# Kernel tuning notes

Measured on AMD Instinct MI355X. Metric: run time of the kernel, lower is better.

## Reference

```python
import math
import jax, jax.numpy as jnp
from jax import lax

D_MODEL = 1024
BATCH = 8
SEQ = 8192
DEPTH = 2

GRID_W = 64
CTX_LEN = 256
MIX_WIDTH = D_MODEL
F_WIDTH = D_MODEL // 4
F_GROUPS = 4
F_GROUP_DIM = F_WIDTH // F_GROUPS
ATT_WIDTH = D_MODEL // 2
ATT_HEADS = 4
V_DIM = ATT_WIDTH // ATT_HEADS
QK_DIM = V_DIM // 2
ATT_SCALE = QK_DIM ** -0.5
Q_BLOCK = 128
ROPE_HALF = QK_DIM // 2
ROPE_FREQS = ROPE_HALF // 2
ROPE_BASE = 10000.0
LRU_WIDTH = D_MODEL // 4
LRU_BLOCKS = 4
LRU_BLOCK_DIM = LRU_WIDTH // LRU_BLOCKS
LRU_C = 8.0
CONV_W = 4
CONV_LEFT = (CONV_W - 1) // 2
Q_OFF = F_WIDTH
K_OFF = Q_OFF + ATT_HEADS * 2 * QK_DIM
V_OFF = K_OFF + ATT_HEADS * 2 * QK_DIM
Y_OFF = V_OFF + ATT_WIDTH
R_OFF = Y_OFF + LRU_WIDTH
IN_WIDTH = R_OFF + LRU_WIDTH
N_GROUPS = 4
EXPERTS_PER_GROUP = 8
N_EXPERTS = N_GROUPS * EXPERTS_PER_GROUP
TOP_K = 2
D_EXPERT = D_MODEL // 2
MOE_BLOCK = 256
N_MOD = 6
EPS = 1e-6


def _rms(x, g):
    xf = x.astype(jnp.float32)
    y = xf * lax.rsqrt(jnp.mean(xf * xf, axis=-1, keepdims=True) + EPS)
    return (y * g.astype(jnp.float32)).astype(x.dtype)


def _modulation(cond, w, b):
    m = jax.nn.silu(cond) @ w + b
    return [m[:, None, i * D_MODEL:(i + 1) * D_MODEL] for i in range(N_MOD)]


def _adaln(x, g, shift, scale):
    return _rms(x, g) * (1 + scale) + shift


def _fourier_mix(u):
    B, T, _ = u.shape
    z = u.astype(jnp.float32).reshape(B, T, F_GROUPS, F_GROUP_DIM)
    y = jnp.fft.fft2(z, axes=(1, 3), norm='ortho').real
    return y.reshape(B, T, F_WIDTH).astype(u.dtype)


def _rope_axis(x, ang):
    cos = jnp.cos(ang)[None, :, None, None, :]
    sin = jnp.sin(ang)[None, :, None, None, :]
    x1, x2 = x[..., :ROPE_FREQS], x[..., ROPE_FREQS:]
    return jnp.concatenate([x1 * cos - x2 * sin, x2 * cos + x1 * sin], axis=-1)


def _rope2d(x, ang_row, ang_col):
    y = jnp.concatenate([_rope_axis(x[..., :ROPE_HALF], ang_row),
                         _rope_axis(x[..., ROPE_HALF:], ang_col)], axis=-1)
    return y.astype(x.dtype)


def _diff_attend(q, k, v, lam):
    s = jnp.einsum('bqhmd,bkhmd->bhmqk', q, k).astype(jnp.float32) * ATT_SCALE
    p = jax.nn.softmax(s, axis=-1)
    a = p[:, :, 0] - lam * p[:, :, 1]
    return jnp.einsum('bhqk,bkhd->bqhd', a.astype(v.dtype), v)


def _diff_head_out(o, subln_g, lam_init):
    B, T = o.shape[0], o.shape[1]
    return (_rms(o, subln_g) * (1 - lam_init)).reshape(B, T, ATT_WIDTH)


def _dwconv_centred(x, w, b):
    T = x.shape[1]
    xp = jnp.pad(x, ((0, 0), (CONV_LEFT, CONV_W - 1 - CONV_LEFT), (0, 0)))
    out = b
    for k in range(CONV_W):
        out = out + xp[:, k:k + T] * w[k]
    return out


def _rglru_coeffs(xr, w_a, b_a, w_x, b_x, lam):
    B, T, _ = xr.shape
    xg = xr.reshape(B, T, LRU_BLOCKS, LRU_BLOCK_DIM)
    r = jax.nn.sigmoid(jnp.einsum('btgi,gio->btgo', xg, w_a).reshape(B, T, LRU_WIDTH) + b_a)
    i = jax.nn.sigmoid(jnp.einsum('btgi,gio->btgo', xg, w_x).reshape(B, T, LRU_WIDTH) + b_x)
    log_a = -LRU_C * r.astype(jnp.float32) * jax.nn.softplus(-lam.astype(jnp.float32))
    a = jnp.exp(log_a)
    bt = jnp.sqrt(-jnp.expm1(2.0 * log_a)) * (i * xr).astype(jnp.float32)
    return a, bt


def _scan_combine(left, right):
    a_l, b_l = left
    a_r, b_r = right
    return a_l * a_r, a_r * b_l + b_r


def _linear_scan(a, b, h0, reverse):
    if h0 is not None:
        idx = -1 if reverse else 0
        b = b.at[:, idx].add(a[:, idx] * h0)
    _, h = lax.associative_scan(_scan_combine, (a, b), reverse=reverse, axis=1)
    return h


def _mixer(hx, hc, p, lam_init, need_ctx):
    B, S, _ = hx.shape
    ux = hx @ p['w_in']
    uc = hc @ p['w_in']

    def split_qkv(u):
        T = u.shape[1]
        q = _rms(u[..., Q_OFF:K_OFF].reshape(B, T, ATT_HEADS, 2, QK_DIM), p['q_norm_g'])
        k = _rms(u[..., K_OFF:V_OFF].reshape(B, T, ATT_HEADS, 2, QK_DIM), p['k_norm_g'])
        v = u[..., V_OFF:Y_OFF].reshape(B, T, ATT_HEADS, V_DIM)
        return q, k, v

    qx, kx, vx = split_qkv(ux)
    qc, kc, vc = split_qkv(uc)
    rows_n = S // GRID_W
    row = jnp.repeat(jnp.arange(rows_n, dtype=jnp.float32), GRID_W)
    col = jnp.tile(jnp.arange(GRID_W, dtype=jnp.float32), rows_n)
    freqs = ROPE_BASE ** (-jnp.arange(ROPE_FREQS, dtype=jnp.float32) / ROPE_FREQS)
    ang_r = row[:, None] * freqs
    ang_c = col[:, None] * freqs
    qx = _rope2d(qx, ang_r, ang_c)
    kx = _rope2d(kx, ang_r, ang_c)
    lam = (jnp.exp(jnp.sum(p['lq1'] * p['lk1']).astype(jnp.float32))
           - jnp.exp(jnp.sum(p['lq2'] * p['lk2']).astype(jnp.float32)) + lam_init)
    k_all = jnp.concatenate([kc, kx], axis=1)
    v_all = jnp.concatenate([vc, vx], axis=1)
    nb = S // Q_BLOCK
    qb = qx.reshape(B, nb, Q_BLOCK, ATT_HEADS, 2, QK_DIM).transpose(1, 0, 2, 3, 4, 5)
    ob = lax.map(lambda qq: _diff_attend(qq, k_all, v_all, lam), qb)
    att_x = _diff_head_out(ob.transpose(1, 0, 2, 3, 4).reshape(B, S, ATT_HEADS, V_DIM),
                           p['subln_g'], lam_init)

    def coeffs(xr, d):
        return _rglru_coeffs(xr, p['gate_a_w'][d], p['gate_a_b'][d], p['gate_x_w'][d],
                             p['gate_x_b'][d], p['lru_lambda'][d])

    xr_c = _dwconv_centred(uc[..., R_OFF:], p['conv_w'], p['conv_b'])
    xr_x = _dwconv_centred(ux[..., R_OFF:], p['conv_w'], p['conv_b'])
    a, bt = coeffs(xr_c, 0)
    hc_f = _linear_scan(a, bt, None, False)
    a, bt = coeffs(xr_c, 1)
    hc_b = _linear_scan(a, bt, None, True)
    a, bt = coeffs(xr_x, 0)
    hx_f = _linear_scan(a, bt, hc_f[:, -1], False)
    a, bt = coeffs(xr_x, 1)
    hx_b = _linear_scan(a, bt, hc_b[:, 0], True)
    rec_x = (jax.nn.gelu(ux[..., Y_OFF:R_OFF]).astype(jnp.float32) * (hx_f + hx_b)).astype(hx.dtype)

    y_x = jnp.concatenate([_fourier_mix(ux[..., :F_WIDTH]), att_x, rec_x], axis=-1) @ p['w_out']
    if not need_ctx:
        return y_x, None
    att_c = _diff_head_out(_diff_attend(qc, kc, vc, lam), p['subln_g'], lam_init)
    rec_c = (jax.nn.gelu(uc[..., Y_OFF:R_OFF]).astype(jnp.float32) * (hc_f + hc_b)).astype(hc.dtype)
    y_c = jnp.concatenate([_fourier_mix(uc[..., :F_WIDTH]), att_c, rec_c], axis=-1) @ p['w_out']
    return y_x, y_c


def _hier_moe(xt, w_group, b_group, w_router, b_router, w1, w3, w2):
    N, D = xt.shape
    gp = jax.nn.softmax((xt @ w_group).astype(jnp.float32) + b_group, axis=-1)
    g_idx = jnp.argmax(gp, axis=-1).astype(jnp.int32)
    p_g = jnp.take_along_axis(gp, g_idx[:, None], axis=1)
    el = (xt @ w_router).astype(jnp.float32) + b_router
    cols = g_idx[:, None] * EXPERTS_PER_GROUP + jnp.arange(EXPERTS_PER_GROUP, dtype=jnp.int32)[None]
    el_g = jnp.take_along_axis(el, cols, axis=1)
    top_v, top_i = lax.top_k(el_g, TOP_K)
    wts = jax.nn.softmax(top_v, axis=-1) * p_g
    eid = g_idx[:, None] * EXPERTS_PER_GROUP + top_i.astype(jnp.int32)

    A = N * TOP_K
    eid_f = eid.reshape(A)
    tok_f = jnp.repeat(jnp.arange(N, dtype=jnp.int32), TOP_K)
    w_f = wts.reshape(A)
    order = jnp.argsort(eid_f)
    se, st, sw = eid_f[order], tok_f[order], w_f[order]
    counts = jnp.zeros((N_EXPERTS,), jnp.int32).at[eid_f].add(1)
    starts = jnp.cumsum(counts) - counts
    padded = (counts + MOE_BLOCK - 1) // MOE_BLOCK * MOE_BLOCK
    pends = jnp.cumsum(padded)
    pstarts = pends - padded
    dest = pstarts[se] + jnp.arange(A, dtype=jnp.int32) - starts[se]
    n_blocks = -(-A // MOE_BLOCK) + N_EXPERTS
    P = n_blocks * MOE_BLOCK
    slot_tok = jnp.full((P,), N, jnp.int32).at[dest].set(st)
    slot_w = jnp.zeros((P,), jnp.float32).at[dest].set(sw)
    block_exp = jnp.minimum(jnp.searchsorted(pends, jnp.arange(n_blocks, dtype=jnp.int32) * MOE_BLOCK,
                                             side='right'), N_EXPERTS - 1).astype(jnp.int32)
    xpad = jnp.concatenate([xt, jnp.zeros((1, D), xt.dtype)], axis=0)

    def body(acc, blk):
        e, toks, ws = blk
        xb = xpad[toks]
        hb = jax.nn.silu(xb @ w1[e]) * (xb @ w3[e])
        yb = (hb @ w2[e]) * ws[:, None].astype(xb.dtype)
        return acc.at[toks].add(yb), None

    acc, _ = lax.scan(body, jnp.zeros((N + 1, D), xt.dtype),
                      (block_exp, slot_tok.reshape(n_blocks, MOE_BLOCK), slot_w.reshape(n_blocks, MOE_BLOCK)))
    return acc[:N]


def setup_inputs(seed: int = 0) -> dict:
    key = jax.random.key(seed)
    ks = jax.random.split(key, 32)
    L, D = DEPTH, D_MODEL

    def nrm(k, shape, s):
        return jax.random.normal(k, shape, jnp.float32) * s

    u = jax.random.uniform(ks[22], (L, 2, LRU_WIDTH), jnp.float32, minval=0.9, maxval=0.999)
    s_lru = u ** (1.0 / LRU_C)
    return {
        'x': nrm(ks[0], (BATCH, SEQ, D), 1.0),
        'c': nrm(ks[1], (BATCH, D), 1.0),
        'ctx': nrm(ks[2], (BATCH, CTX_LEN, D), 1.0),
        'c_ctx': nrm(ks[3], (D,), 1.0),
        'w_mod': nrm(ks[4], (L, D, N_MOD * D), 0.5 * D ** -0.5),
        'b_mod': nrm(ks[5], (L, N_MOD * D), 0.01),
        'norm1_g': 1.0 + nrm(ks[6], (L, D), 0.02),
        'norm2_g': 1.0 + nrm(ks[7], (L, D), 0.02),
        'w_in': nrm(ks[8], (L, D, IN_WIDTH), D ** -0.5),
        'q_norm_g': 1.0 + nrm(ks[9], (L, QK_DIM), 0.02),
        'k_norm_g': 1.0 + nrm(ks[10], (L, QK_DIM), 0.02),
        'lambda_q1': nrm(ks[11], (L, QK_DIM), 0.1),
        'lambda_k1': nrm(ks[12], (L, QK_DIM), 0.1),
        'lambda_q2': nrm(ks[13], (L, QK_DIM), 0.1),
        'lambda_k2': nrm(ks[14], (L, QK_DIM), 0.1),
        'subln_g': 1.0 + nrm(ks[15], (L, V_DIM), 0.02),
        'conv_w': nrm(ks[16], (L, CONV_W, LRU_WIDTH), CONV_W ** -0.5),
        'conv_b': nrm(ks[17], (L, LRU_WIDTH), 0.01),
        'gate_a_w': nrm(ks[18], (L, 2, LRU_BLOCKS, LRU_BLOCK_DIM, LRU_BLOCK_DIM), LRU_BLOCK_DIM ** -0.5),
        'gate_a_b': nrm(ks[19], (L, 2, LRU_WIDTH), 0.01),
        'gate_x_w': nrm(ks[20], (L, 2, LRU_BLOCKS, LRU_BLOCK_DIM, LRU_BLOCK_DIM), LRU_BLOCK_DIM ** -0.5),
        'gate_x_b': nrm(ks[21], (L, 2, LRU_WIDTH), 0.01),
        'lru_lambda': jnp.log(s_lru) - jnp.log1p(-s_lru),
        'w_out': nrm(ks[23], (L, MIX_WIDTH, D), MIX_WIDTH ** -0.5),
        'w_group': nrm(ks[24], (L, D, N_GROUPS), D ** -0.5),
        'b_group': nrm(ks[25], (L, N_GROUPS), 0.01),
# ... rest of the reference not shown
```

## Files before the change

### kernel.hip

```cpp
#include <hip/hip_runtime.h>
#include <hip/hip_cooperative_groups.h>
#include <cstdio>
namespace cg = cooperative_groups;

typedef _Float16 half_t;
typedef _Float16 h8 __attribute__((ext_vector_type(8)));
typedef _Float16 h4 __attribute__((ext_vector_type(4)));
typedef __fp16 fp16x2 __attribute__((ext_vector_type(2)));
typedef unsigned u4 __attribute__((ext_vector_type(4)));
typedef float f4 __attribute__((ext_vector_type(4)));
typedef float f16v __attribute__((ext_vector_type(16)));
#define DI __device__ __forceinline__
__device__ __forceinline__ int tid_opaque() { int t = threadIdx.x; asm volatile("" : "+v"(t)); return t; }
#define TIDX tid_opaque()

constexpr int D = 1024, NB_ = 8, SEQ = 8192, CL = 256;
constexpr int TC = NB_ * CL;
constexpr int TX = NB_ * SEQ;
constexpr int TA = TC + TX;
constexpr int KV = CL + SEQ;
constexpr int NIN = 2560;
constexpr int LCAP = 2 * TA;
constexpr float EPS = 1e-6f;

struct Params {
  const float *x, *c, *ctx, *c_ctx, *w_mod, *b_mod, *norm1_g, *norm2_g, *w_in, *q_norm_g, *k_norm_g, *lq1, *lk1, *lq2, *lk2,
      *subln_g, *conv_w, *conv_b, *gate_a_w, *gate_a_b, *gate_x_w, *gate_x_b, *lru_lambda, *w_out, *w_group, *b_group,
      *w_router, *b_router, *w1, *w3, *w2;
  float* out; char* ws;
  half_t *WtIn, *WtOut, *Wt1, *Wt3, *Wt2;
  float* mod; float2* rope; float2* tw; half_t *DA, *DB, *DC; float* consts; int* cnt; int* qctr; float* tokW; int* list;
  float* xcbuf; half_t* WrH;
  half_t *hx, *mix, *q, *kall, *vT, *QF, *gy, *rr; float2* lsum; float* lcar; half_t* GA; half_t *H, *yA;
};


constexpr size_t al256(size_t x) { return (x + 255) & ~(size_t)255; }
constexpr size_t O_WtIn = 0;
constexpr size_t O_WtOut = O_WtIn + al256((size_t)2 * NIN * 1024 * 2);
constexpr size_t O_Wt1 = O_WtOut + al256((size_t)2 * 1024 * 1024 * 2);
constexpr size_t O_Wt3 = O_Wt1 + al256((size_t)64 * 524288 * 2);
constexpr size_t O_Wt2 = O_Wt3 + al256((size_t)64 * 524288 * 2);
constexpr size_t O_mod = O_Wt2 + al256((size_t)64 * 524288 * 2);
constexpr size_t O_rope = O_mod + al256((size_t)2 * 9 * 6144 * 4);
constexpr size_t O_tw = O_rope + al256(128 * 16 * 8);
constexpr size_t O_DA = O_tw + al256(8192 * 8);
constexpr size_t O_DB = O_DA + al256(16384 * 2);
constexpr size_t O_DC = O_DB + al256(32768 * 2);
constexpr size_t O_consts = O_DC + al256(131072 * 2);
constexpr size_t O_cnt = O_consts + 256;
constexpr size_t O_qctr = O_cnt + 256;
constexpr size_t O_bar = O_qctr + 256;
constexpr size_t O_tokW = O_bar + 256;
constexpr size_t O_list = O_tokW + al256((size_t)2 * TA * 4);
constexpr size_t O_xcbuf = O_list + al256((size_t)32 * LCAP * 4);
constexpr size_t O_WrT = O_xcbuf + al256((size_t)TC * D * 4);
constexpr size_t O_hx = O_WrT + al256((size_t)2 * 2 * 48 * 1024 * 2);
constexpr size_t O_mix = O_hx + al256((size_t)TA * D * 2);
constexpr size_t O_regB = O_mix + al256((size_t)TA * D * 2);
constexpr size_t O_q = O_regB;
constexpr size_t O_kall = O_q + al256((size_t)TA * 512 * 2);
constexpr size_t O_vT = O_kall + al256((size_t)NB_ * KV * 512 * 2);
constexpr size_t O_QF = O_vT + al256((size_t)NB_ * 4 * 128 * KV * 2);
constexpr size_t O_gy = O_QF + al256((size_t)TA * 512 * 2);
constexpr size_t O_rr = O_gy + al256((size_t)TA * 256 * 2);
constexpr size_t O_lsum = O_rr + al256((size_t)TA * 256 * 2);
constexpr size_t O_lcar = O_lsum + al256((size_t)16 * 132 * 256 * 8);
constexpr size_t O_GA = O_lcar + al256((size_t)16 * 132 * 256 * 4);
constexpr size_t O_mixer_end = O_GA + al256((size_t)NB_ * 64 * 256 * 256 * 2);
constexpr size_t O_H = O_regB;
constexpr size_t O_yA = O_H + al256((size_t)(2 * TA + 32 * 256) * 512 * 2);
constexpr size_t O_moe_end = O_yA + al256((size_t)2 * TA * D * 2);
constexpr size_t WS_NEED = O_mixer_end > O_moe_end ? O_mixer_end : O_moe_end;
DI void bind_ws(Params& P) {
  char* w = P.ws;
  P.WtIn = (half_t*)(w + O_WtIn); P.WtOut = (half_t*)(w + O_WtOut); P.Wt1 = (half_t*)(w + O_Wt1); P.Wt3 = (half_t*)(w + O_Wt3); P.Wt2 = (half_t*)(w + O_Wt2);
  P.mod = (float*)(w + O_mod); P.rope = (float2*)(w + O_rope); P.tw = (float2*)(w + O_tw); P.DA = (half_t*)(w + O_DA); P.DB = (half_t*)(w + O_DB); P.DC = (half_t*)(w + O_DC);
  P.consts = (float*)(w + O_consts); P.cnt = (int*)(w + O_cnt); P.qctr = (int*)(w + O_qctr); P.tokW = (float*)(w + O_tokW); P.list = (int*)(w + O_list);
  P.xcbuf = (float*)(w + O_xcbuf); P.WrH = (half_t*)(w + O_WrT); P.hx = (half_t*)(w + O_hx); P.mix = (half_t*)(w + O_mix);
  P.q = (half_t*)(w + O_q); P.kall = (half_t*)(w + O_kall); P.vT = (half_t*)(w + O_vT); P.QF = (half_t*)(w + O_QF); P.gy = (half_t*)(w + O_gy); P.rr = (half_t*)(w + O_rr);
  P.lsum = (float2*)(w + O_lsum); P.lcar = (float*)(w + O_lcar); P.GA = (half_t*)(w + O_GA); P.H = (half_t*)(w + O_H); P.yA = (half_t*)(w + O_yA);
}
DI float shx(float v, int o) { int ln = TIDX & 63; return __builtin_bit_cast(float, __builtin_amdgcn_ds_bpermute((ln ^ o) << 2, __builtin_bit_cast(int, v))); }
DI float shi(float v, int idx) { return __builtin_bit_cast(float, __builtin_amdgcn_ds_bpermute(idx << 2, __builtin_bit_cast(int, v))); }
DI float wave_sum(float v) {
#pragma unroll
  for (int o = 32; o; o >>= 1) v += shx(v, o);
  return v;
}
DI void glds16(const void* g, void* l) {
  __builtin_amdgcn_global_load_lds((const unsigned*)g, (unsigned*)l, 16, 0, 0);
}
DI void wait_vm0() { asm volatile("s_waitcnt vmcnt(0)" ::: "memory"); }
DI f4 mfma16(h8 a, h8 b, f4 c) { return __builtin_amdgcn_mfma_f32_16x16x32_f16(a, b, c, 0, 0, 0); }
DI f16v mfma32(h8 a, h8 b, f16v c) { return __builtin_amdgcn_mfma_f32_32x32x16_f16(a, b, c, 0, 0, 0); }
DI unsigned pk2(float a, float b) { fp16x2 r = __builtin_amdgcn_cvt_pkrtz(a, b); return __builtin_bit_cast(unsigned, r); }
DI float sigmoidf_(float x) { return 1.f / (1.f + __expf(-x)); }
DI float gelu_tanh(float x) {
  float u = 0.7978845608028654f * (x + 0.044715f * x * x * x);
  float e = __expf(2.f * u);
  float t = 1.f - 2.f / (e + 1.f);
  return 0.5f * x * (1.f + t);
}
DI int row_mod(int r) { return r < TC ? 8 : ((r - TC) >> 13); }

DI void transpose_tile4(const float* src, int lds_, half_t* dst, int ldd, float* tile) {
  const int tid = TIDX;
  {
    const int k0 = tid >> 6, c4 = tid & 63;
    const float* sp = src + (size_t)k0 * lds_ + c4 * 4;
    float* tp = tile + (c4 >> 4) * 4352 + k0 * 68 + (c4 & 15) * 4;
#pragma unroll
    for (int i = 0; i < 16; i++) *(float4*)(tp + i * 4 * 68) = *(const float4*)(sp + (size_t)i * 4 * lds_);
  }
  __syncthreads();
#pragma unroll
  for (int i = 0; i < 8; i++) {
    int idx = i * 256 + tid, j = idx >> 9, r = idx & 511, kc = r >> 6, n = r & 63;
    const float* t = tile + j * 4352 + kc * 8 * 68 + n;
    h8 o;
#pragma unroll
    for (int u = 0; u < 8; u++) o[u] = (half_t)t[u * 68];
    *(h8*)(dst + (size_t)(j * 64 + n) * ldd + kc * 8) = o;
  }
  __syncthreads();
}

DI void phase0(const Params& P, char* smem) {
  float* tile = (float*)smem;
  const int tid = TIDX;
  constexpr int NT = 6528, NF = 128, NM = 192, NX = 6;
// ... 205 lines not shown
#pragma unroll 4
    for (int kk = 0; kk < 32; kk++) {
      const int k0 = kk * 32;
      float x[8], g[8], s1[8], s0[8];
      *(float4*)&x[0] = *(const float4*)(xm + k0); *(float4*)&x[4] = *(const float4*)(xm + k0 + 4);
      *(float4*)&g[0] = *(const float4*)(gam + fq * 8 + k0); *(float4*)&g[4] = *(const float4*)(gam + fq * 8 + k0 + 4);
      *(float4*)&s1[0] = *(const float4*)(sc + k0); *(float4*)&s1[4] = *(const float4*)(sc + k0 + 4);
      *(float4*)&s0[0] = *(const float4*)(sh + k0); *(float4*)&s0[4] = *(const float4*)(sh + k0 + 4);
      h8 hi, lo;
#pragma unroll
      for (int i = 0; i < 8; i++) {
        float v = x[i] * rstd * g[i] * (1.f + s1[i]) + s0[i];
        hi[i] = (half_t)v; lo[i] = (half_t)(v - (float)hi[i]);
      }
      *(h8*)(hxo + k0) = hi;
#pragma unroll
      for (int n3 = 0; n3 < 3; n3++) {
        h8 bh = *(const h8*)(Whi + (size_t)(n3 * 16 + fr) * 1024 + k0 + fq * 8);
        h8 bl = *(const h8*)(Wlo + (size_t)(n3 * 16 + fr) * 1024 + k0 + fq * 8);
        acc[n3] = mfma16(hi, bh, acc[n3]); acc[n3] = mfma16(lo, bh, acc[n3]); acc[n3] = mfma16(hi, bl, acc[n3]);
      }
    }
    __builtin_amdgcn_wave_barrier();
#pragma unroll
    for (int n3 = 0; n3 < 3; n3++)
#pragma unroll
      for (int j = 0; j < 4; j++) lg[(fq * 4 + j) * 48 + n3 * 16 + fr] = acc[n3][j];
    __builtin_amdgcn_wave_barrier();
    if (lane < 16) {
      const int r = r0 + lane;
      const float* L = lg + lane * 48;
      float gl[4]; int gi = 0;
#pragma unroll
      for (int j = 0; j < 4; j++) gl[j] = L[j] + P.b_group[l * 4 + j];
      float gm = gl[0];
#pragma unroll
      for (int j = 1; j < 4; j++) if (gl[j] > gm) { gm = gl[j]; gi = j; }
      float gs = 0.f;
#pragma unroll
      for (int j = 0; j < 4; j++) gs += expf(gl[j] - gm);
      const float pg = 1.f / gs;
      float el[8];
#pragma unroll
      for (int j = 0; j < 8; j++) el[j] = L[4 + gi * 8 + j] + P.b_router[l * 32 + gi * 8 + j];
      int i0 = 0; float v0 = el[0];
#pragma unroll
      for (int j = 1; j < 8; j++) if (el[j] > v0) { v0 = el[j]; i0 = j; }
      int i1 = -1; float v1 = -3.0e38f;
#pragma unroll
      for (int j = 0; j < 8; j++) if (j != i0 && el[j] > v1) { v1 = el[j]; i1 = j; }
      const float ex = expf(v1 - v0);
      const float w0 = pg / (1.f + ex), w1 = pg * ex / (1.f + ex);
      const int e0 = gi * 8 + i0, e1 = gi * 8 + i1;
      int p0 = atomicAdd(&P.cnt[l * 32 + e0], 1); P.list[(size_t)e0 * LCAP + p0] = 2 * r;
      int p1 = atomicAdd(&P.cnt[l * 32 + e1], 1); P.list[(size_t)e1 * LCAP + p1] = 2 * r + 1;
      P.tokW[2 * r] = w0; P.tokW[2 * r + 1] = w1;
    }
    __builtin_amdgcn_wave_barrier();
  }
}

DI h8 lds128(unsigned a) { h8 r; asm volatile("ds_read_b128 %0, %1" : "=v"(r) : "v"(a)); return r; }
DI void tie(h8& x) { asm volatile("" : "+v"(x)); }
DI unsigned lds_addr(const void* p) { return (unsigned)(size_t)p; }
#define WAIT_LGKM(n) asm volatile("s_waitcnt lgkmcnt(" #n ")" ::: "memory")
DI void raw_barrier() { asm volatile("" ::: "memory"); __builtin_amdgcn_s_barrier(); asm volatile("" ::: "memory"); }
DI void slot_rc(int i, int& row, int& coff) { int s = i * 256 + TIDX; row = s >> 3; coff = ((s & 7) ^ ((row >> 1) & 7)) * 8; }

template <class AF, class BF>
DI void gemm_prologue(AF aptr, BF bptr, int nk, char* smem) {
  const int tid = TIDX;
#pragma unroll
  for (int st = 0; st < 2; st++) {
    if (st < nk) {
      char* d = smem + st * 49152 + tid * 16;
#pragma unroll
      for (int i = 0; i < 8; i++) glds16(aptr(i) + st * 64, d + i * 4096);
#pragma unroll
      for (int i = 0; i < 4; i++) glds16(bptr(i) + st * 64, d + 32768 + i * 4096);
    }
  }
}
template <bool PRE = false, class AF, class BF>
DI void gemm256(AF aptr, BF bptr, int nk, char* smem, f4 (&acc)[8][4]) {
  const int tid = TIDX, lane = tid & 63, wave = tid >> 6, fr = lane & 15, fq = lane >> 4, wr = wave >> 1, wc = wave & 1;
#pragma unroll
  for (int m = 0; m < 8; m++)
#pragma unroll
    for (int n = 0; n < 4; n++) acc[m][n] = (f4){0.f, 0.f, 0.f, 0.f};
  auto issue = [&](int kt, int st) {
    char* d = smem + st * 49152 + tid * 16;
#pragma unroll
    for (int i = 0; i < 8; i++) glds16(aptr(i) + kt * 64, d + i * 4096);
#pragma unroll
    for (int i = 0; i < 4; i++) glds16(bptr(i) + kt * 64, d + 32768 + i * 4096);
  };
  const unsigned sw = (unsigned)((fq ^ (fr >> 1)) << 4);
  const unsigned offA = (wr * 128 + fr) * 128 + sw, offB = 32768 + (wc * 64 + fr) * 128 + sw;
  const unsigned sbase = lds_addr(smem);
  if (!PRE) { issue(0, 0); if (nk > 1) issue(1, 1); }
  int st = 0;
#pragma unroll 1
  for (int kt = 0; kt < nk; kt++) {
    if (kt + 1 < nk) asm volatile("s_waitcnt vmcnt(12)" ::: "memory"); else wait_vm0();
    raw_barrier();
    if (kt + 2 < nk) issue(kt + 2, st == 0 ? 2 : st - 1);
    const unsigned base = sbase + st * 49152;
    st = st == 2 ? 0 : st + 1;
    h8 a0[8], b0[4], a1[8], b1[4];
// ... 148 lines not shown
            float ss = 0.f;
#pragma unroll
            for (int n = 0; n < 4; n++) ss += acc[m][n][j] * acc[m][n][j];
            ss = dpp_row_sum(ss);
            const float rstd = rsqrtf(ss * (1.f / 64.f) + EPS);
            float o[4];
#pragma unroll
            for (int n = 0; n < 4; n++) o[n] = acc[m][n][j] * rstd * gg[n];
            if (!isctx) {
              const float2 cr = rr2[mh], cc = rcl[(mm * 16 + fq * 4 + j) * 16 + fr];
              float a0 = o[0] * cr.x - o[1] * cr.y, a1 = o[1] * cr.x + o[0] * cr.y;
              float a2 = o[2] * cc.x - o[3] * cc.y, a3 = o[3] * cc.x + o[2] * cc.y;
              o[0] = a0; o[1] = a1; o[2] = a2; o[3] = a3;
            }
#pragma unroll
            for (int n = 0; n < 4; n++) stage_put(stg, mm, n, j, fr, fq, o[n]);
          }
        }
        stage_flush(stg, mh, [&](int r) { return base + (size_t)r * 512; }, noscale);
      }
    } else {
      const int head = nt - 12;
#pragma unroll
      for (int m = 0; m < 8; m++)
#pragma unroll
        for (int n = 0; n < 4; n++) {
          h4 o; o[0] = (half_t)acc[m][n][0]; o[1] = (half_t)acc[m][n][1]; o[2] = (half_t)acc[m][n][2]; o[3] = (half_t)acc[m][n][3];
          int d = wc * 64 + n * 16 + fr;
          asm volatile("" : "+v"(d) :: "memory");
          *(h4*)(P.vT + ((size_t)(b * 4 + head) * 128 + d) * KV + pos0 + m * 16 + fq * 4) = o;
        }
    }
    mt = mt2; nt = nt2; it = it2; have = have2; a0 = a1; b0 = b1;
  }
}

DI void gemm_out_phase(const Params& P, int l, char* smem) {
  const int tid = TIDX, lane = tid & 63, wave = tid >> 6, fr = lane & 15, fq = lane >> 4, wr = wave >> 1, wc = wave & 1;
  const half_t* Wt = P.WtOut + (size_t)l * 1048576;
  const int mt0 = l == 0 ? 0 : TC / 256;
  const int sc = slot_col(), srow = tid >> 3;
#pragma unroll 1
  for (int it = 0;; it++) {
    int mt, nt;
    if (!xcd_tile(it, 264 - mt0, 8, mt, nt)) break;
    mt += mt0;
    if (mt >= 264) continue;
    asm volatile("" : "+s"(mt), "+s"(nt));
    f4 acc[8][4];
    {
      const half_t* a0 = P.mix + (size_t)(mt * 256 + srow) * D + sc; const half_t* b0 = Wt + (size_t)(nt * 128 + srow) * D + sc;
      gemm256([&](int i) { return a0 + (size_t)i * 32 * D; }, [&](int i) { return b0 + (size_t)i * 32 * D; }, 16, smem, acc);
    }
    const int r0 = mt * 256 + wr * 128;
    const int n = row_mod(r0);
    const float* g1 = P.mod + (size_t)(l * 9 + n) * 6144 + 2 * 1024;
    const float* res; float* dst;
    if (r0 < TC) { res = P.ctx + (size_t)r0 * D; dst = P.xcbuf + (size_t)r0 * D; }
    else { dst = P.out + (size_t)(r0 - TC) * D; res = l == 0 ? P.x + (size_t)(r0 - TC) * D : dst; }
#pragma unroll
    for (int m = 0; m < 8; m++) {
      int rb = m * 16 + fq * 4;
      asm volatile("" : "+v"(rb) :: "memory");
#pragma unroll
      for (int nn = 0; nn < 4; nn++) {
        const int c = nt * 128 + wc * 64 + nn * 16 + fr; const float g = g1[c];
#pragma unroll
        for (int j = 0; j < 4; j++) { size_t o = (size_t)(rb + j) * D + c; dst[o] = res[o] + g * acc[m][nn][j]; }
      }
    }
  }
}

DI void moe_prefix(const Params& P, int l, int* tb) {
  __syncthreads();
  if (TIDX == 0) { int s = 0; for (int e = 0; e < 32; e++) { tb[e] = s; s += (P.cnt[l * 32 + e] + 255) >> 8; } tb[32] = s; }
  __syncthreads();
}
DI void moe_e1_phase(const Params& P, int l, char* smem, int* tb) {
  const int tid = TIDX;
  moe_prefix(P, l, tb);
  const int sc = slot_col(), srow = tid >> 3;
  const int MT = tb[32];
  auto setup = [&](int rt, int nt, int (&tok)[8], const half_t*& w1, const half_t*& w3) {
    int e = 0;
    while (tb[e + 1] <= rt) e++;
    const int rl = rt - tb[e], cnt = P.cnt[l * 32 + e];
    const int* lst = P.list + (size_t)e * LCAP;
    w1 = P.Wt1 + ((size_t)(l * 32 + e) * 512 + nt * 64) * 1024 + sc;
    w3 = P.Wt3 + ((size_t)(l * 32 + e) * 512 + nt * 64) * 1024 + sc;
#pragma unroll
    for (int i = 0; i < 8; i++) tok[i] = lst[min(rl * 256 + i * 32 + srow, cnt - 1)] >> 1;
  };
  int it = 0, rt, nt;
  bool have = next_tile(it, MT, 8, rt, nt);
  int tok[8]; const half_t* w1 = nullptr; const half_t* w3 = nullptr;
  if (have) {
    asm volatile("" : "+s"(rt), "+s"(nt));
    setup(rt, nt, tok, w1, w3);
    gemm_prologue([&](int i) { return P.hx + (size_t)tok[i] * D + sc; }, [&](int i) { return ((i & 1) ? w3 : w1) + (size_t)((i >> 1) * 32 + srow) * 1024; }, 16, smem);
  }
#pragma unroll 1
  while (have) {
    f4 acc[8][4];
    gemm256<true>([&](int i) { return P.hx + (size_t)tok[i] * D + sc; },
                  [&](int i) { return ((i & 1) ? w3 : w1) + (size_t)((i >> 1) * 32 + srow) * 1024; }, 16, smem, acc);
    int it2 = it + 1, rt2, nt2;
    const bool have2 = next_tile(it2, MT, 8, rt2, nt2);
    int tok2[8]; const half_t* w1n = w1; const half_t* w3n = w3;
#pragma unroll
    for (int i = 0; i < 8; i++) tok2[i] = tok[i];
    if (have2) {
      asm volatile("" : "+s"(rt2), "+s"(nt2));
      setup(rt2, nt2, tok2, w1n, w3n);
      gemm_prologue([&](int i) { return P.hx + (size_t)tok2[i] * D + sc; }, [&](int i) { return ((i & 1) ? w3n : w1n) + (size_t)((i >> 1) * 32 + srow) * 1024; }, 16, smem);
    }
    {
      const int tid2 = TIDX, lane2 = tid2 & 63, wave2 = tid2 >> 6, fr2 = lane2 & 15, fq2 = lane2 >> 4, wr2 = wave2 >> 1, wc2 = wave2 & 1;
      char* stg = smem + 98304 + wave2 * 12288;
      half_t* Hd = P.H + ((size_t)rt * 256 + wr2 * 128) * 512 + nt * 64 + wc2 * 32;
#pragma unroll
      for (int h = 0; h < 2; h++) {
#pragma unroll
        for (int ml = 0; ml < 4; ml++)
#pragma unroll
          for (int n = 0; n < 2; n++)
#pragma unroll
            for (int j = 0; j < 4; j++) {
              float a1 = acc[h * 4 + ml][n][j], a3 = acc[h * 4 + ml][n + 2][j];
              *(half_t*)(stg + (ml * 16 + fq2 * 4 + j) * 80 + (n * 16 + fr2) * 2) = (half_t)(a1 * sigmoidf_(a1) * a3);
            }
        __builtin_amdgcn_wave_barrier();
#pragma unroll
        for (int i = 0; i < 4; i++) {
          const int c = i * 64 + lane2, row = c >> 2, c16 = c & 3;
          h8 v = *(const h8*)(stg + row * 80 + c16 * 16);
          *(h8*)(Hd + (size_t)(h * 64 + row) * 512 + c16 * 8) = v;
        }
        __builtin_amdgcn_wave_barrier();
      }
    }
    rt = rt2; nt = nt2; it = it2; have = have2; w1 = w1n; w3 = w3n;
#pragma unroll
    for (int i = 0; i < 8; i++) tok[i] = tok2[i];
  }
}
DI void moe_e2_phase(const Params& P, int l, char* smem, int* tb) {
  const int tid = TIDX;
  moe_prefix(P, l, tb);
  const int sc = slot_col(), srow = tid >> 3;
  const int MT = tb[32];
  auto ptrs = [&](int rt, int nt, const half_t*& a0, const half_t*& b0) {
    int e = 0;
    while (tb[e + 1] <= rt) e++;
    a0 = P.H + ((size_t)rt * 256 + srow) * 512 + sc;
    b0 = P.Wt2 + ((size_t)(l * 32 + e) * 1024 + nt * 128 + srow) * 512 + sc;
  };
  int it = 0, rt, nt;
  bool have = next_tile(it, MT, 8, rt, nt);
  const half_t* a0 = nullptr; const half_t* b0 = nullptr;
  if (have) {
    asm volatile("" : "+s"(rt), "+s"(nt));
    ptrs(rt, nt, a0, b0);
    gemm_prologue([&](int i) { return a0 + (size_t)i * 32 * 512; }, [&](int i) { return b0 + (size_t)i * 32 * 512; }, 8, smem);
  }
#pragma unroll 1
  while (have) {
    f4 acc[8][4];
    gemm256<true>([&](int i) { return a0 + (size_t)i * 32 * 512; }, [&](int i) { return b0 + (size_t)i * 32 * 512; }, 8, smem, acc);
    const int tid2 = TIDX, lane2 = tid2 & 63, wave2 = tid2 >> 6, wr2 = wave2 >> 1, wc2 = wave2 & 1;
    int e = 0;
    while (tb[e + 1] <= rt) e++;
    const int rl = rt - tb[e], cnt = P.cnt[l * 32 + e];
    const int* lst = P.list + (size_t)e * LCAP;
    int aa[2][8]; float ww[2][8];
#pragma unroll
    for (int h = 0; h < 2; h++)
#pragma unroll
      for (int i = 0; i < 8; i++) {
        const int idx = rl * 256 + wr2 * 128 + h * 64 + ((i * 64 + lane2) >> 3);
        aa[h][i] = idx < cnt ? lst[idx] : -1;
      }
#pragma unroll
    for (int h = 0; h < 2; h++)
#pragma unroll
      for (int i = 0; i < 8; i++) ww[h][i] = aa[h][i] >= 0 ? P.tokW[aa[h][i]] : 0.f;
#pragma unroll
    for (int h = 0; h < 2; h++)
#pragma unroll
      for (int i = 0; i < 8; i++) asm volatile("" : "+v"(ww[h][i]), "+v"(aa[h][i]));
    int it2 = it + 1, rt2, nt2;
    const bool have2 = next_tile(it2, MT, 8, rt2, nt2);
    const half_t* a1 = a0; const half_t* b1 = b0;
    if (have2) {
      asm volatile("" : "+s"(rt2), "+s"(nt2));
      ptrs(rt2, nt2, a1, b1);
      gemm_prologue([&](int i) { return a1 + (size_t)i * 32 * 512; }, [&](int i) { return b1 + (size_t)i * 32 * 512; }, 8, smem);
    }
    {
      char* stg = smem + 98304 + wave2 * 12288;
      const int fr2 = lane2 & 15, fq2 = lane2 >> 4;
#pragma unroll
      for (int h = 0; h < 2; h++) {
#pragma unroll
        for (int ml = 0; ml < 4; ml++)
#pragma unroll
          for (int n = 0; n < 4; n++)
#pragma unroll
            for (int j = 0; j < 4; j++) stage_put(stg, ml, n, j, fr2, fq2, acc[h * 4 + ml][n][j]);
        __builtin_amdgcn_wave_barrier();
#pragma unroll
        for (int i = 0; i < 8; i++) {
          const int c = i * 64 + lane2, row = c >> 3, c16 = c & 7;
          h8 v = *(const h8*)(stg + row * 144 + c16 * 16);
          if (aa[h][i] >= 0) {
            const float w = ww[h][i];
#pragma unroll
            for (int u = 0; u < 8; u++) v[u] = (half_t)(w * (float)v[u]);
            *(h8*)(P.yA + (size_t)aa[h][i] * D + nt * 128 + wc2 * 64 + c16 * 8) = v;
          }
        }
        __builtin_amdgcn_wave_barrier();
      }
    }
    rt = rt2; nt = nt2; it = it2; have = have2; a0 = a1; b0 = b1;
  }
}

DI int swap23(int x) { return (x & ~12) | ((x & 4) << 1) | ((x & 8) >> 1); }
DI void attn_item(const Params& P, int l, int b, int head, int row0, int nkeys, char* smem) {
  const int tid = TIDX, lane = tid & 63, wave = tid >> 6, ql = lane & 31, hh = lane >> 5;
  const float lam = P.consts[l * 4 + 0], negc = -P.consts[l * 4 + 1], lam_init = P.consts[l * 4 + 2];
  const int myrow = row0 + wave * 32 + ql;
  h8 qf[2][4];
  {
    const half_t* qp = P.q + (size_t)myrow * 512 + head * 128 + hh * 8;
#pragma unroll
    for (int m = 0; m < 2; m++)
#pragma unroll
      for (int s = 0; s < 4; s++) { qf[m][s] = *(const h8*)(qp + m * 64 + s * 16); }
#pragma unroll
    for (int m = 0; m < 2; m++)
#pragma unroll
      for (int s = 0; s < 4; s++) tie(qf[m][s]);
  }
  f16v o0[4], o1[4];
#pragma unroll
  for (int dt = 0; dt < 4; dt++)
#pragma unroll
    for (int i = 0; i < 16; i++) { o0[dt][i] = 0.f; o1[dt][i] = 0.f; }
  float ls0 = 0.f, ls1 = 0.f;
  const half_t* kp[4]; const half_t* vp[4];
  {
    const half_t* kbase = P.kall + (size_t)b * KV * 512 + head * 128;
    const half_t* vbase = P.vT + (size_t)(b * 4 + head) * 128 * KV;
#pragma unroll
    for (int i = 0; i < 4; i++) {
      int s = i * 256 + tid;
      int row = s >> 4, c = (s & 15) ^ (row & 15); kp[i] = kbase + (size_t)row * 512 + c * 8;
      int vr = s >> 3, vc = (s & 7) ^ ((vr >> 1) & 7); vp[i] = vbase + (size_t)vr * KV + vc * 8;
    }
  }
  const int ntile = nkeys >> 6;
  const unsigned sbase = lds_addr(smem);
  auto issue = [&](int t) {
    char* d = smem + (t % 3) * 32768 + tid * 16;
#pragma unroll
    for (int i = 0; i < 4; i++) { glds16(kp[i] + (size_t)t * 64 * 512, d + i * 4096); glds16(vp[i] + t * 64, d + 16384 + i * 4096); }
  };
  unsigned koff[2];
  const int kr_lo = swap23(ql), ksw = kr_lo & 15;
  koff[0] = kr_lo * 256; koff[1] = (32 + kr_lo) * 256;
  unsigned voff[4];
#pragma unroll
  for (int dt = 0; dt < 4; dt++) { int vrow = dt * 32 + ql; voff[dt] = 16384 + vrow * 128; }
  const int vsw = (ql >> 1) & 7;
  f16v negcv;
#pragma unroll
  for (int i = 0; i < 16; i++) negcv[i] = negc;
  h8 pp0[2], pp1[2];
  unsigned pendV = 0; int pendkt = 0; bool pend = false;
  auto half_step = [&](h8 (&kf)[8], unsigned cur, int kt) {
    h8 vf[8];
    if (pend) {
#pragma unroll
      for (int sp = 0; sp < 2; sp++)
#pragma unroll
        for (int dt = 0; dt < 4; dt++) vf[sp * 4 + dt] = lds128(pendV + voff[dt] + (((pendkt * 4 + sp * 2 + hh) ^ vsw) << 4));
    }
    f16v s0 = mfma32(kf[0], qf[0][0], negcv), s1 = mfma32(kf[4], qf[1][0], negcv);
#pragma unroll
    for (int st = 1; st < 4; st++) { s0 = mfma32(kf[st], qf[0][st], s0); s1 = mfma32(kf[4 + st], qf[1][st], s1); }
    if (pend) {
      WAIT_LGKM(0);
#pragma unroll
      for (int i = 0; i < 8; i++) tie(vf[i]);
#pragma unroll
      for (int sp = 0; sp < 2; sp++)
#pragma unroll
        for (int dt = 0; dt < 4; dt++) { o0[dt] = mfma32(vf[sp * 4 + dt], pp0[sp], o0[dt]); o1[dt] = mfma32(vf[sp * 4 + dt], pp1[sp], o1[dt]); }
    }
#pragma unroll
    for (int i = 0; i < 16; i++) { s0[i] = __builtin_amdgcn_exp2f(s0[i]); ls0 += s0[i]; s1[i] = __builtin_amdgcn_exp2f(s1[i]); ls1 += s1[i]; }
#pragma unroll
    for (int sp = 0; sp < 2; sp++) {
      u4 a, c;
      a[0] = pk2(s0[8*sp+0], s0[8*sp+1]); a[1] = pk2(s0[8*sp+2], s0[8*sp+3]); a[2] = pk2(s0[8*sp+4], s0[8*sp+5]); a[3] = pk2(s0[8*sp+6], s0[8*sp+7]);
      c[0] = pk2(s1[8*sp+0], s1[8*sp+1]); c[1] = pk2(s1[8*sp+2], s1[8*sp+3]); c[2] = pk2(s1[8*sp+4], s1[8*sp+5]); c[3] = pk2(s1[8*sp+6], s1[8*sp+7]);
      pp0[sp] = __builtin_bit_cast(h8, a); pp1[sp] = __builtin_bit_cast(h8, c);
    }
    pend = true; pendV = cur; pendkt = kt;
  };
  issue(0);
#pragma unroll 1
  for (int t = 0; t < ntile; t++) {
    wait_vm0();
    raw_barrier();
    if (t + 1 < ntile) issue(t + 1);
    const unsigned cur = sbase + (t % 3) * 32768;
    h8 kfa[8], kfb[8];
#pragma unroll
    for (int st = 0; st < 4; st++) {
      kfa[st] = lds128(cur + koff[0] + (((st * 2 + hh) ^ ksw) << 4));
      kfa[4 + st] = lds128(cur + koff[0] + (((8 + st * 2 + hh) ^ ksw) << 4));
    }
#pragma unroll
    for (int st = 0; st < 4; st++) {
      kfb[st] = lds128(cur + koff[1] + (((st * 2 + hh) ^ ksw) << 4));
      kfb[4 + st] = lds128(cur + koff[1] + (((8 + st * 2 + hh) ^ ksw) << 4));
    }
    WAIT_LGKM(8);
#pragma unroll
    for (int i = 0; i < 8; i++) tie(kfa[i]);
    half_step(kfa, cur, 0);
    WAIT_LGKM(0);
#pragma unroll
    for (int i = 0; i < 8; i++) tie(kfb[i]);
    half_step(kfb, cur, 1);
  }
  {
    h8 vf[8];
#pragma unroll
    for (int sp = 0; sp < 2; sp++)
#pragma unroll
      for (int dt = 0; dt < 4; dt++) vf[sp * 4 + dt] = lds128(pendV + voff[dt] + (((pendkt * 4 + sp * 2 + hh) ^ vsw) << 4));
    WAIT_LGKM(0);
#pragma unroll
    for (int i = 0; i < 8; i++) tie(vf[i]);
#pragma unroll
    for (int sp = 0; sp < 2; sp++)
#pragma unroll
      for (int dt = 0; dt < 4; dt++) { o0[dt] = mfma32(vf[sp * 4 + dt], pp0[sp], o0[dt]); o1[dt] = mfma32(vf[sp * 4 + dt], pp1[sp], o1[dt]); }
  }
  raw_barrier();
  ls0 += shx(ls0, 32); ls1 += shx(ls1, 32);
  const float i0 = 1.f / ls0, i1 = lam / ls1;
  float ss = 0.f;
#pragma unroll
  for (int dt = 0; dt < 4; dt++)
#pragma unroll
    for (int i = 0; i < 16; i++) { float v = o0[dt][i] * i0 - o1[dt][i] * i1; o0[dt][i] = v; ss += v * v; }
  ss += shx(ss, 32);
  const float mult = rsqrtf(ss * (1.f / 128.f) + EPS) * (1.f - lam_init);
  const float* sg = P.subln_g + l * 128;
  half_t* dst = P.mix + (size_t)myrow * D + 256 + head * 128;
#pragma unroll
  for (int dt = 0; dt < 4; dt++)
#pragma unroll
    for (int g = 0; g < 4; g++) {
      const int d0 = dt * 32 + 8 * g + 4 * hh;
      float4 gv = *(const float4*)(sg + d0);
      h4 o; o[0] = (half_t)(o0[dt][4*g] * mult * gv.x); o[1] = (half_t)(o0[dt][4*g+1] * mult * gv.y);
// ... 342 lines not shown
    grid_barrier(bar, (++bk) * gridDim.x);
#if PH & 16
    if (blockIdx.x >= gridDim.x - 16) lru_carry_item(P, gridDim.x - 1 - blockIdx.x);
    for (int it = blockIdx.x; it < 1024; it += gridDim.x) fftB_item(P, it, smem);
#endif
    grid_barrier(bar, (++bk) * gridDim.x);
#if PH & 512
    {
      const int g = blockIdx.x & 3;
      for (int u = blockIdx.x >> 2; u < NB_ * 132; u += gridDim.x >> 2) lru_tile(P, l, u / 132, u % 132, g, smem, true);
    }
#endif
    grid_barrier(bar, (++bk) * gridDim.x);
#if PH & 32
    gemm_out_phase(P, l, smem);
#endif
    grid_barrier(bar, (++bk) * gridDim.x);
#if PH & 64
    row2_phase(P, l, l == 0 ? 0 : TC, smem);
#endif
    grid_barrier(bar, (++bk) * gridDim.x);
#if PH & 128
    moe_e1_phase(P, l, smem, tb);
#ifdef DUP_GEMM
    grid_barrier(bar, (++bk) * gridDim.x);
    moe_e1_phase(P, l, smem, tb);
#endif
#endif
    grid_barrier(bar, (++bk) * gridDim.x);
#if PH & 256
    moe_e2_phase(P, l, smem, tb);
#ifdef DUP_GEMM
    grid_barrier(bar, (++bk) * gridDim.x);
    moe_e2_phase(P, l, smem, tb);
#endif
#endif
    grid_barrier(bar, (++bk) * gridDim.x);
  }
#if PH & 2
  row1_phase(P, 1, -1, TC);
#endif
}

extern "C" void kernel_launch(void* const* d_in, const int* in_sizes, int n_in, void* d_out, int out_size, void* d_ws, size_t ws_size,
                              hipStream_t stream) {
  static int grid_blocks = 0;
  if (!grid_blocks) {
    int dev = 0, cus = 0, per_cu = 0;
    hipGetDevice(&dev);
    hipDeviceGetAttribute(&cus, hipDeviceAttributeMultiprocessorCount, dev);
    hipOccupancyMaxActiveBlocksPerMultiprocessor(&per_cu, fwd_megakernel, 256, 0);
    if (per_cu > 2) per_cu = 2;
    grid_blocks = cus * per_cu;
  }
  Params p{};
  const float** pin = (const float**)&p;
  for (int i = 0; i < 31; i++) pin[i] = (const float*)d_in[i];
  p.out = (float*)d_out;
  p.ws = (char*)d_ws;
  if (WS_NEED > ws_size) { fprintf(stderr, "workspace too small: need %zu have %zu\n", (size_t)WS_NEED, ws_size); return; }
  hipMemsetAsync((char*)d_ws + O_bar, 0, 256, stream);
  void* args[] = {&p};
  hipError_t e = hipLaunchCooperativeKernel((void*)fwd_megakernel, dim3(grid_blocks), dim3(256), args, 0, stream);
  if (e != hipSuccess) fprintf(stderr, "cooperative launch failed: %s (grid %d)\n", hipGetErrorString(e), grid_blocks);
}
```

Before: 11.13 ms.

## Deepen attention prefetch, stage residual epilogue via LDS, store router weights per list

```diff
diff --git a/kernel.hip b/kernel.hip
--- a/kernel.hip
+++ b/kernel.hip
@@ -29,7 +29,7 @@
       *w_router, *b_router, *w1, *w3, *w2;
   float* out; char* ws;
   half_t *WtIn, *WtOut, *Wt1, *Wt3, *Wt2;
-  float* mod; float2* rope; float2* tw; half_t *DA, *DB, *DC; float* consts; int* cnt; int* qctr; float* tokW; int* list;
+  float* mod; float2* rope; float2* tw; half_t *DA, *DB, *DC; float* consts; int* cnt; int* qctr; float* tokW; int* list; float* listW;
   float* xcbuf; half_t* WrH;
   half_t *hx, *mix, *q, *kall, *vT, *QF, *gy, *rr; float2* lsum; float* lcar; half_t* GA; half_t *H, *yA;
 };
@@ -53,7 +53,8 @@
 constexpr size_t O_bar = O_qctr + 256;
 constexpr size_t O_tokW = O_bar + 256;
 constexpr size_t O_list = O_tokW + al256((size_t)2 * TA * 4);
-constexpr size_t O_xcbuf = O_list + al256((size_t)32 * LCAP * 4);
+constexpr size_t O_listW = O_list + al256((size_t)32 * LCAP * 4);
+constexpr size_t O_xcbuf = O_listW + al256((size_t)32 * LCAP * 4);
 constexpr size_t O_WrT = O_xcbuf + al256((size_t)TC * D * 4);
 constexpr size_t O_hx = O_WrT + al256((size_t)2 * 2 * 48 * 1024 * 2);
 constexpr size_t O_mix = O_hx + al256((size_t)TA * D * 2);
@@ -76,7 +77,7 @@
   char* w = P.ws;
   P.WtIn = (half_t*)(w + O_WtIn); P.WtOut = (half_t*)(w + O_WtOut); P.Wt1 = (half_t*)(w + O_Wt1); P.Wt3 = (half_t*)(w + O_Wt3); P.Wt2 = (half_t*)(w + O_Wt2);
   P.mod = (float*)(w + O_mod); P.rope = (float2*)(w + O_rope); P.tw = (float2*)(w + O_tw); P.DA = (half_t*)(w + O_DA); P.DB = (half_t*)(w + O_DB); P.DC = (half_t*)(w + O_DC);
-  P.consts = (float*)(w + O_consts); P.cnt = (int*)(w + O_cnt); P.qctr = (int*)(w + O_qctr); P.tokW = (float*)(w + O_tokW); P.list = (int*)(w + O_list);
+  P.consts = (float*)(w + O_consts); P.cnt = (int*)(w + O_cnt); P.qctr = (int*)(w + O_qctr); P.tokW = (float*)(w + O_tokW); P.list = (int*)(w + O_list); P.listW = (float*)(w + O_listW);
   P.xcbuf = (float*)(w + O_xcbuf); P.WrH = (half_t*)(w + O_WrT); P.hx = (half_t*)(w + O_hx); P.mix = (half_t*)(w + O_mix);
   P.q = (half_t*)(w + O_q); P.kall = (half_t*)(w + O_kall); P.vT = (half_t*)(w + O_vT); P.QF = (half_t*)(w + O_QF); P.gy = (half_t*)(w + O_gy); P.rr = (half_t*)(w + O_rr);
   P.lsum = (float2*)(w + O_lsum); P.lcar = (float*)(w + O_lcar); P.GA = (half_t*)(w + O_GA); P.H = (half_t*)(w + O_H); P.yA = (half_t*)(w + O_yA);
@@ -388,9 +389,8 @@
       const float ex = expf(v1 - v0);
       const float w0 = pg / (1.f + ex), w1 = pg * ex / (1.f + ex);
       const int e0 = gi * 8 + i0, e1 = gi * 8 + i1;
-      int p0 = atomicAdd(&P.cnt[l * 32 + e0], 1); P.list[(size_t)e0 * LCAP + p0] = 2 * r;
-      int p1 = atomicAdd(&P.cnt[l * 32 + e1], 1); P.list[(size_t)e1 * LCAP + p1] = 2 * r + 1;
-      P.tokW[2 * r] = w0; P.tokW[2 * r + 1] = w1;
+      int p0 = atomicAdd(&P.cnt[l * 32 + e0], 1); P.list[(size_t)e0 * LCAP + p0] = 2 * r; P.listW[(size_t)e0 * LCAP + p0] = w0;
+      int p1 = atomicAdd(&P.cnt[l * 32 + e1], 1); P.list[(size_t)e1 * LCAP + p1] = 2 * r + 1; P.listW[(size_t)e1 * LCAP + p1] = w1;
     }
     __builtin_amdgcn_wave_barrier();
   }
@@ -645,21 +645,36 @@
       const half_t* a0 = P.mix + (size_t)(mt * 256 + srow) * D + sc; const half_t* b0 = Wt + (size_t)(nt * 128 + srow) * D + sc;
       gemm256([&](int i) { return a0 + (size_t)i * 32 * D; }, [&](int i) { return b0 + (size_t)i * 32 * D; }, 16, smem, acc);
     }
-    const int r0 = mt * 256 + wr * 128;
-    const int n = row_mod(r0);
-    const float* g1 = P.mod + (size_t)(l * 9 + n) * 6144 + 2 * 1024;
-    const float* res; float* dst;
-    if (r0 < TC) { res = P.ctx + (size_t)r0 * D; dst = P.xcbuf + (size_t)r0 * D; }
-    else { dst = P.out + (size_t)(r0 - TC) * D; res = l == 0 ? P.x + (size_t)(r0 - TC) * D : dst; }
-#pragma unroll
-    for (int m = 0; m < 8; m++) {
-      int rb = m * 16 + fq * 4;
-      asm volatile("" : "+v"(rb) :: "memory");
-#pragma unroll
-      for (int nn = 0; nn < 4; nn++) {
-        const int c = nt * 128 + wc * 64 + nn * 16 + fr; const float g = g1[c];
-#pragma unroll
-        for (int j = 0; j < 4; j++) { size_t o = (size_t)(rb + j) * D + c; dst[o] = res[o] + g * acc[m][nn][j]; }
+    {
+      const int tid2 = TIDX, lane2 = tid2 & 63, wave2 = tid2 >> 6, fr2 = lane2 & 15, fq2 = lane2 >> 4, wr2 = wave2 >> 1, wc2 = wave2 & 1;
+      const int r0 = mt * 256 + wr2 * 128;
+      const int n = row_mod(r0);
+      const int cbase = nt * 128 + wc2 * 64;
+      const float4 g4 = *(const float4*)(P.mod + (size_t)(l * 9 + n) * 6144 + 2 * 1024 + cbase + fr2 * 4);
+      const float* res; float* dst;
+      if (r0 < TC) { res = P.ctx + (size_t)r0 * D; dst = P.xcbuf + (size_t)r0 * D; }
+      else { dst = P.out + (size_t)(r0 - TC) * D; res = l == 0 ? P.x + (size_t)(r0 - TC) * D : dst; }
+      res += cbase + fr2 * 4; dst += cbase + fr2 * 4;
+      float* stg = (float*)(smem + 98304 + wave2 * 12288);
+#pragma unroll
+      for (int q = 0; q < 4; q++) {
+#pragma unroll
+        for (int ml = 0; ml < 2; ml++)
+#pragma unroll
+          for (int nn = 0; nn < 4; nn++)
+#pragma unroll
+            for (int j = 0; j < 4; j++) stg[(ml * 16 + fq2 * 4 + j) * 68 + nn * 16 + fr2] = acc[q * 2 + ml][nn][j];
+        __builtin_amdgcn_wave_barrier();
+#pragma unroll
+        for (int i = 0; i < 8; i++) {
+          const int row = i * 4 + fq2;
+          const float4 a = *(const float4*)(stg + row * 68 + fr2 * 4);
+          const size_t o = (size_t)(q * 32 + row) * D;
+          float4 r = *(const float4*)(res + o);
+          r.x += g4.x * a.x; r.y += g4.y * a.y; r.z += g4.z * a.z; r.w += g4.w * a.w;
+          *(float4*)(dst + o) = r;
+        }
+        __builtin_amdgcn_wave_barrier();
       }
     }
   }
@@ -759,29 +774,23 @@
   }
 #pragma unroll 1
   while (have) {
-    f4 acc[8][4];
-    gemm256<true>([&](int i) { return a0 + (size_t)i * 32 * 512; }, [&](int i) { return b0 + (size_t)i * 32 * 512; }, 8, smem, acc);
     const int tid2 = TIDX, lane2 = tid2 & 63, wave2 = tid2 >> 6, wr2 = wave2 >> 1, wc2 = wave2 & 1;
     int e = 0;
     while (tb[e + 1] <= rt) e++;
     const int rl = rt - tb[e], cnt = P.cnt[l * 32 + e];
-    const int* lst = P.list + (size_t)e * LCAP;
+    const int* lst = P.list + (size_t)e * LCAP; const float* lstw = P.listW + (size_t)e * LCAP;
     int aa[2][8]; float ww[2][8];
 #pragma unroll
     for (int h = 0; h < 2; h++)
 #pragma unroll
       for (int i = 0; i < 8; i++) {
         const int idx = rl * 256 + wr2 * 128 + h * 64 + ((i * 64 + lane2) >> 3);
-        aa[h][i] = idx < cnt ? lst[idx] : -1;
-      }
-#pragma unroll
-    for (int h = 0; h < 2; h++)
-#pragma unroll
-      for (int i = 0; i < 8; i++) ww[h][i] = aa[h][i] >= 0 ? P.tokW[aa[h][i]] : 0.f;
-#pragma unroll
-    for (int h = 0; h < 2; h++)
-#pragma unroll
-      for (int i = 0; i < 8; i++) asm volatile("" : "+v"(ww[h][i]), "+v"(aa[h][i]));
+        const int ic = min(idx, cnt - 1);
+        const int av = lst[ic]; const float wv = lstw[ic];
+        aa[h][i] = idx < cnt ? av : -1; ww[h][i] = wv;
+      }
+    f4 acc[8][4];
+    gemm256<true>([&](int i) { return a0 + (size_t)i * 32 * 512; }, [&](int i) { return b0 + (size_t)i * 32 * 512; }, 8, smem, acc);
     int it2 = it + 1, rt2, nt2;
     const bool have2 = next_tile(it2, MT, 8, rt2, nt2);
     const half_t* a1 = a0; const half_t* b1 = b0;
@@ -857,7 +866,7 @@
   const int ntile = nkeys >> 6;
   const unsigned sbase = lds_addr(smem);
   auto issue = [&](int t) {
-    char* d = smem + (t % 3) * 32768 + tid * 16;
+    char* d = smem + (t & 3) * 32768 + tid * 16;
 #pragma unroll
     for (int i = 0; i < 4; i++) { glds16(kp[i] + (size_t)t * 64 * 512, d + i * 4096); glds16(vp[i] + t * 64, d + 16384 + i * 4096); }
   };
@@ -905,12 +914,13 @@
     pend = true; pendV = cur; pendkt = kt;
   };
   issue(0);
+  if (ntile > 1) issue(1);
 #pragma unroll 1
   for (int t = 0; t < ntile; t++) {
-    wait_vm0();
+    if (t + 1 < ntile) asm volatile("s_waitcnt vmcnt(8)" ::: "memory"); else wait_vm0();
     raw_barrier();
-    if (t + 1 < ntile) issue(t + 1);
-    const unsigned cur = sbase + (t % 3) * 32768;
+    if (t + 2 < ntile) issue(t + 2);
+    const unsigned cur = sbase + (t & 3) * 32768;
     h8 kfa[8], kfb[8];
 #pragma unroll
     for (int st = 0; st < 4; st++) {
@@ -1359,7 +1369,9 @@
     hipOccupancyMaxActiveBlocksPerMultiprocessor(&per_cu, fwd_megakernel, 256, 0);
     if (per_cu > 2) per_cu = 2;
     grid_blocks = cus * per_cu;
-  }
+    if (grid_blocks > 256) grid_blocks = 256;
+  }
+  if (grid_blocks != 256) { fprintf(stderr, "need 256 co-resident blocks, have %d\n", grid_blocks); return; }
   Params p{};
   const float** pin = (const float**)&p;
   for (int i = 0; i < 31; i++) pin[i] = (const float*)d_in[i];
```

Result: faster. 10.66 ms (median of 2 runs) (-4.1%).
